# Kernel tuning notes

Measured on AMD Instinct MI355X. Metric: run time of the kernel, lower is better.

The kernel has to match this reference:

```python
"""One inference step of a 2-layer hybrid decoder trunk (YOCO-style dual path).

Layer pattern (DEPTH layers, N_A = DEPTH // 2 pooling layers, then N_B = DEPTH - N_A MLA layers):
  A layer : h += pool_scale * GroupLinear(causal multi-scale mean pool(u) - u),  u = RMSNorm(h)
  B layer : h += MLA(RMSNorm(h)) attending to ONE shared compressed latent + rotary key,
            computed once from the stream after the last A layer (incl. its MLP and PLE add)
  every layer then: h += W2 relu(W1 RMSNorm(h))^2 ;  h += sigmoid(RMSNorm(h) Wg) * (p[i] Wp)
  final RMSNorm.

Inputs:
  x_prompt (BATCH, SEQ, D_MODEL), x_sample (DEC_BATCH, DEC_SEQ, D_MODEL)
  p_prompt (DEPTH, BATCH, SEQ, PLE_DIM), p_sample (DEPTH, DEC_BATCH, DEC_SEQ, PLE_DIM)
  state_pool (N_A, DEC_BATCH, POOL_BUF, D_MODEL): last POOL_BUF normalised pooling inputs
  cache_latent (N_POOL_PAGES, PAGE_SIZE, KV_RANK), cache_krope (N_POOL_PAGES, PAGE_SIZE, QK_ROPE): paged
  page_table (DEC_BATCH, PAST_LEN // PAGE_SIZE) int32, then the weights.

Returns the tuple
  (y_prompt (BATCH, SEQ, D_MODEL),
   y_sample (DEC_BATCH, DEC_SEQ, D_MODEL),
   pool_prompt (N_A, BATCH, POOL_BUF, D_MODEL),
   pool_sample (N_A, DEC_BATCH, POOL_BUF, D_MODEL),
   latent_prompt (BATCH, SEQ, KV_RANK), krope_prompt (BATCH, SEQ, QK_ROPE),
   latent_sample (DEC_BATCH, DEC_SEQ, KV_RANK), krope_sample (DEC_BATCH, DEC_SEQ, QK_ROPE))
"""
import math
import jax, jax.numpy as jnp
from jax import lax

D_MODEL = 1024
BATCH = 2
SEQ = 8192
DEPTH = 2
DEC_BATCH = 128
DEC_SEQ = 8
PAST_LEN = 8192
PAGE_SIZE = 128

N_A = DEPTH // 2
N_B = DEPTH - N_A
POOL_WINDOWS = (2, 4, 8, 16)
POOL_GROUPS = 4
POOL_GC = D_MODEL // POOL_GROUPS
POOL_BUF = max(POOL_WINDOWS) - 1
N_HEADS = D_MODEL // 128
Q_RANK = 3 * D_MODEL // 8
KV_RANK = D_MODEL // 4
QK_NOPE = 128
QK_ROPE = 64
V_DIM = 128
SM_SCALE = 1.0 / math.sqrt(QK_NOPE + QK_ROPE)
ROPE_THETA = 10000.0
D_FF = 4 * D_MODEL
PLE_DIM = 256
Q_BLOCK = 128
NORM_EPS = 1e-6
NEG_INF = -1e30


def _rmsnorm(x, g):
    xf = x.astype(jnp.float32)
    y = xf * lax.rsqrt(jnp.mean(xf * xf, axis=-1, keepdims=True) + NORM_EPS)
    return (y * g.astype(jnp.float32)).astype(x.dtype)


def _rope(x, pos):
    half = x.shape[-1] // 2
    inv_freq = jnp.power(ROPE_THETA, -jnp.arange(half, dtype=jnp.float32) / half)
    ang = pos.astype(jnp.float32)[:, None] * inv_freq[None, :]
    cos = jnp.cos(ang)[:, None, :]
    sin = jnp.sin(ang)[:, None, :]
    xf = x.astype(jnp.float32)
    x1, x2 = xf[..., :half], xf[..., half:]
    return jnp.concatenate([x1 * cos - x2 * sin, x2 * cos + x1 * sin], axis=-1).astype(x.dtype)


def _pool_mixer(u, buf, start_pos, w_grp, scale):
    T = u.shape[1]
    u_ext = jnp.concatenate([buf.astype(u.dtype), u], axis=1)
    cs = jnp.cumsum(u_ext.astype(jnp.float32), axis=1)
    cs = jnp.concatenate([jnp.zeros_like(cs[:, :1]), cs], axis=1)
    end = cs[:, POOL_BUF + 1:POOL_BUF + 1 + T]
    pos = start_pos + jnp.arange(T)
    uf = u.astype(jnp.float32)
    diffs = []
    for g, w in enumerate(POOL_WINDOWS):
        sl = slice(g * POOL_GC, (g + 1) * POOL_GC)
        win = end[..., sl] - cs[:, POOL_BUF + 1 - w:POOL_BUF + 1 - w + T, sl]
        cnt = jnp.minimum(pos + 1, w).astype(jnp.float32)[None, :, None]
        diffs.append(win / cnt - uf[..., sl])
    d = jnp.stack(diffs, axis=2).astype(u.dtype)
    mixed = jnp.einsum('btgc,gcd->btgd', d, w_grp).reshape(u.shape)
    return mixed * scale, u_ext[:, -POOL_BUF:]


def _shared_kv(h, pos, norm_kv, w_dkv, kv_norm):
    ckr = _rmsnorm(h, norm_kv) @ w_dkv
    c = _rmsnorm(ckr[..., :KV_RANK], kv_norm)
    kr = _rope(ckr[..., KV_RANK:][:, :, None, :], pos)[:, :, 0, :]
    return c, kr


def _mla_queries(u, pos, w_dq, q_norm, w_uq, w_uk):
    cq = _rmsnorm(u @ w_dq, q_norm)
    q = jnp.einsum('btr,rhe->bthe', cq, w_uq)
    q_lat = jnp.einsum('bthn,rhn->bthr', q[..., :QK_NOPE], w_uk)
    return q_lat, _rope(q[..., QK_NOPE:], pos)


def _latent_attend(q_lat, q_rope, parts):
    scores = []
    for c, kr, mask in parts:
        s = (jnp.einsum('bqhr,bkr->bhqk', q_lat, c)
             + jnp.einsum('bqhe,bke->bhqk', q_rope, kr)).astype(jnp.float32) * SM_SCALE
        if mask is not None:
            s = jnp.where(mask, s, NEG_INF)
        scores.append(s)
    probs = jax.nn.softmax(jnp.concatenate(scores, axis=-1), axis=-1)
    outs = []
    off = 0
    for c, _, _ in parts:
        n = c.shape[1]
        outs.append(jnp.einsum('bhqk,bkr->bqhr', probs[..., off:off + n].astype(c.dtype), c))
        off += n
    return sum(outs[1:], outs[0])


def _prompt_attention(q_lat, q_rope, c, kr):
    b, S = q_lat.shape[:2]
    nb = S // Q_BLOCK
    k_pos = jnp.arange(S)

    def blk(args):
        ql, qr, qpos = args
        mask = k_pos[None, :] <= qpos[:, None]
        return _latent_attend(ql, qr, [(c, kr, mask)])

    def split(a):
        return jnp.moveaxis(a.reshape((b, nb, Q_BLOCK) + a.shape[2:]), 1, 0)

    out = lax.map(blk, (split(q_lat), split(q_rope), k_pos.reshape(nb, Q_BLOCK)))
    return jnp.moveaxis(out, 0, 1).reshape((b, S) + out.shape[3:])


def _trunk(x, p, pool_state, past_c, past_kr, start_pos, w):
    T = x.shape[1]
    pos = start_pos + jnp.arange(T)
    h = x
    new_pool = []
    c = kr = None
    for i in range(DEPTH):
        u = _rmsnorm(h, w['norm_mix'][i])
        if i < N_A:
            mix, buf = _pool_mixer(u, pool_state[i], start_pos, w['pool_w'][i], w['pool_scale'][i])
            new_pool.append(buf)
        else:
            j = i - N_A
            q_lat, q_rope = _mla_queries(u, pos, w['w_dq'][j], w['q_norm'][j], w['w_uq'][j], w['w_uk'])
            if past_c is None:
                att = _prompt_attention(q_lat, q_rope, c, kr)
            else:
                causal = jnp.arange(T)[None, :] <= jnp.arange(T)[:, None]
                att = _latent_attend(q_lat, q_rope, [(past_c, past_kr, None), (c, kr, causal)])
            o = jnp.einsum('bqhr,rhv->bqhv', att, w['w_uv'])
            mix = jnp.einsum('bqhv,hvd->bqd', o, w['w_o'][j])
        h = h + mix
        a = jax.nn.relu(_rmsnorm(h, w['norm_mlp'][i]) @ w['w_up'][i])
        h = h + (a * a) @ w['w_down'][i]
        gate = jax.nn.sigmoid(_rmsnorm(h, w['norm_ple'][i]) @ w['w_ple_gate'][i])
        h = h + gate * (p[i] @ w['w_ple_proj'][i])
        if i == N_A - 1:
            c, kr = _shared_kv(h, pos, w['norm_kv'], w['w_dkv'], w['kv_norm'])
    return _rmsnorm(h, w['norm_final']), jnp.stack(new_pool), c, kr


def setup_inputs(seed: int = 0) -> dict:
    key = jax.random.key(seed)
    ks = iter(jax.random.split(key, 40))
    f32 = jnp.float32

    def nrm(shape, scale=1.0):
        return jax.random.normal(next(ks), shape, f32) * scale

    def gain(shape):
        return 1.0 + 0.1 * nrm(shape)

    n_pages = PAST_LEN // PAGE_SIZE
    n_pool = (DEC_BATCH * n_pages * 5) // 4
    page_table = jax.random.permutation(next(ks), n_pool)[:DEC_BATCH * n_pages]
    page_table = page_table.reshape(DEC_BATCH, n_pages).astype(jnp.int32)
    return {
        'x_prompt': nrm((BATCH, SEQ, D_MODEL)),
        'x_sample': nrm((DEC_BATCH, DEC_SEQ, D_MODEL)),
        'p_prompt': nrm((DEPTH, BATCH, SEQ, PLE_DIM)),
        'p_sample': nrm((DEPTH, DEC_BATCH, DEC_SEQ, PLE_DIM)),
        'state_pool': nrm((N_A, DEC_BATCH, POOL_BUF, D_MODEL)),
        'cache_latent': nrm((n_pool, PAGE_SIZE, KV_RANK)),
        'cache_krope': nrm((n_pool, PAGE_SIZE, QK_ROPE)),
        'page_table': page_table,
        'norm_mix': gain((DEPTH, D_MODEL)),
        'norm_mlp': gain((DEPTH, D_MODEL)),
        'norm_ple': gain((DEPTH, D_MODEL)),
        'pool_w': nrm((N_A, POOL_GROUPS, POOL_GC, POOL_GC), POOL_GC ** -0.5),
        'pool_scale': gain((N_A, D_MODEL)),
        'norm_kv': gain((D_MODEL,)),
        'w_dkv': nrm((D_MODEL, KV_RANK + QK_ROPE), D_MODEL ** -0.5),
        'kv_norm': gain((KV_RANK,)),
        'w_uk': nrm((KV_RANK, N_HEADS, QK_NOPE), KV_RANK ** -0.5),
        'w_uv': nrm((KV_RANK, N_HEADS, V_DIM), KV_RANK ** -0.5),
        'w_dq': nrm((N_B, D_MODEL, Q_RANK), D_MODEL ** -0.5),
        'q_norm': gain((N_B, Q_RANK)),
        'w_uq': nrm((N_B, Q_RANK, N_HEADS, QK_NOPE + QK_ROPE), Q_RANK ** -0.5),
        'w_o': nrm((N_B, N_HEADS, V_DIM, D_MODEL), (N_HEADS * V_DIM) ** -0.5),
        'w_up': nrm((DEPTH, D_MODEL, D_FF), D_MODEL ** -0.5),
        'w_down': nrm((DEPTH, D_FF, D_MODEL), D_FF ** -0.5),
        'w_ple_gate': nrm((DEPTH, D_MODEL, D_MODEL), D_MODEL ** -0.5),
        'w_ple_proj': nrm((DEPTH, PLE_DIM, D_MODEL), PLE_DIM ** -0.5),
        'norm_final': gain((D_MODEL,)),
    }


def reference(x_prompt, x_sample, p_prompt, p_sample, state_pool, cache_latent, cache_krope, page_table,
              norm_mix, norm_mlp, norm_ple, pool_w, pool_scale, norm_kv, w_dkv, kv_norm, w_uk, w_uv,
              w_dq, q_norm, w_uq, w_o, w_up, w_down, w_ple_gate, w_ple_proj, norm_final):
    w = dict(norm_mix=norm_mix, norm_mlp=norm_mlp, norm_ple=norm_ple, pool_w=pool_w,
             pool_scale=pool_scale, norm_kv=norm_kv, w_dkv=w_dkv, kv_norm=kv_norm, w_uk=w_uk,
             w_uv=w_uv, w_dq=w_dq, q_norm=q_norm, w_uq=w_uq, w_o=w_o, w_up=w_up, w_down=w_down,
             w_ple_gate=w_ple_gate, w_ple_proj=w_ple_proj, norm_final=norm_final)
    zero_pool = jnp.zeros((N_A, x_prompt.shape[0], POOL_BUF, D_MODEL), x_prompt.dtype)
    y_prompt, pool_prompt, latent_prompt, krope_prompt = _trunk(
        x_prompt, p_prompt, zero_pool, None, None, 0, w)
    b = page_table.shape[0]
    n_past = page_table.shape[1] * PAGE_SIZE
    past_c = cache_latent[page_table].reshape(b, n_past, KV_RANK)
    past_kr = cache_krope[page_table].reshape(b, n_past, QK_ROPE)
    y_sample, pool_sample, latent_sample, krope_sample = _trunk(
        x_sample, p_sample, state_pool, past_c, past_kr, PAST_LEN, w)
    return (y_prompt, y_sample, pool_prompt, pool_sample, latent_prompt, krope_prompt, latent_sample, krope_sample)
```

## Files before the change

### kernel.hip

```cpp
#include <hip/hip_runtime.h>
#include <cstdio>
#include <cstdint>

#ifndef MK_N_LAUNCHES
#define MK_N_LAUNCHES 1
#endif

#define GAS __attribute__((address_space(1)))
#define LAS __attribute__((address_space(3)))
typedef unsigned short bf16_t;
typedef short bf16x8 __attribute__((ext_vector_type(8)));
typedef float f32x4 __attribute__((ext_vector_type(4)));
typedef float f32x16 __attribute__((ext_vector_type(16)));
typedef unsigned u32x2 __attribute__((ext_vector_type(2)));
typedef unsigned u32x4 __attribute__((ext_vector_type(4)));

constexpr int D = 1024, FF = 4096, PLE = 256, SEQ = 8192, NBATCH = 2, DB = 128, DS = 8;
constexpr int MP = NBATCH * SEQ;
constexpr int MS = DB * DS;
constexpr int M = MP + MS;
constexpr int KVR = 256, ROPE = 64, QR = 384, NH = 8, NOPE = 128, VD = 128, QH = NOPE + ROPE;
constexpr int NDKVQ = 768;
constexpr int PAST = 8192, PAGE = 128, NPG = PAST / PAGE;
constexpr float EPS = 1e-6f;
// ... 60 lines not shown
__device__ __forceinline__ float bf2f(unsigned short b) { return __builtin_bit_cast(float, ((unsigned)b) << 16); }
__device__ __forceinline__ f32x4 unpk4(u32x2 w) { f32x4 r; r.x = __builtin_bit_cast(float, w.x << 16); r.y = __builtin_bit_cast(float, w.x & 0xffff0000u); r.z = __builtin_bit_cast(float, w.y << 16); r.w = __builtin_bit_cast(float, w.y & 0xffff0000u); return r; }
__device__ __forceinline__ bf16x8 pack8(const float* v) { u32x4 w; w.x = pk2(v[0], v[1]); w.y = pk2(v[2], v[3]); w.z = pk2(v[4], v[5]); w.w = pk2(v[6], v[7]); return __builtin_bit_cast(bf16x8, w); }
__device__ __forceinline__ bf16x8 pack8v(f32x4 a, f32x4 b) { u32x4 w; w.x = pk2(a.x, a.y); w.y = pk2(a.z, a.w); w.z = pk2(b.x, b.y); w.w = pk2(b.z, b.w); return __builtin_bit_cast(bf16x8, w); }
__device__ __forceinline__ float wave_sum(float v) {
#pragma unroll
    for (int o = 1; o < 64; o <<= 1) v += __shfl_xor(v, o);
    return v;
}
__device__ __forceinline__ int crow(int r, int hi) { return (r & 3) + 8 * (r >> 2) + 4 * hi; }
#define LDS_WAIT() asm volatile("s_waitcnt lgkmcnt(0)" ::: "memory")
#define VM_WAIT() asm volatile("s_waitcnt vmcnt(0)" ::: "memory")

#define XB_TMO      128
#define XB_XCNT(j)  (256  + 64 * (j))
#define XB_XSUB(j)  (1280 + 64 * (j))
#define XB_XGEN(j)  (2304 + 64 * (j))
#define XB_TOP      3328
#define XB_TOPGEN   3392
#define XCD_BAR_WORDS 3456
#define XB_SPIN_CAP (1u << 18)
__device__ __forceinline__ unsigned xb_ld(unsigned* p)              { return __hip_atomic_load(p, __ATOMIC_RELAXED, __HIP_MEMORY_SCOPE_AGENT); }
__device__ __forceinline__ unsigned xb_add(unsigned* p, unsigned v) { return __hip_atomic_fetch_add(p, v, __ATOMIC_RELAXED, __HIP_MEMORY_SCOPE_AGENT); }
__device__ __forceinline__ unsigned xb_xcc_id() { return (unsigned)__builtin_amdgcn_s_getreg((3 << 11) | 20) & 0xFu; }
#define XB_SPIN(cond, bar) do { unsigned _sp = 0; while (cond) { __builtin_amdgcn_s_sleep(1); \
    if ((++_sp & 255u) == 0u) { if (xb_ld(&(bar)[XB_TMO])) break; if (_sp > XB_SPIN_CAP) { atomicAdd(&(bar)[XB_TMO], 1u); break; } } } } while (0)
struct XcdBarrier { unsigned* bar; unsigned x; volatile LAS unsigned* st; };
__device__ __forceinline__ XcdBarrier xcd_barrier_post(unsigned* bar, volatile LAS unsigned* st) {
    XcdBarrier b; b.bar = bar; b.x = xb_xcc_id(); b.st = st;
    if (threadIdx.x == 0) (void)xb_add(&bar[XB_XCNT(b.x)], 1u);
    return b;
}
__device__ __forceinline__ void xcd_barrier_complete(unsigned* bar, unsigned x, unsigned& nloc, unsigned& nx) {
    const unsigned G = gridDim.x * gridDim.y * gridDim.z;
    unsigned sum, cnt, mine, sp = 0u;
    for (;;) {
        sum = 0u; cnt = 0u; mine = 0u;
#pragma unroll
        for (unsigned j = 0; j < 16; ++j) { const unsigned c = xb_ld(&bar[XB_XCNT(j)]); sum += c; cnt += (c > 0u) ? 1u : 0u; mine = (j == x) ? c : mine; }
        if (sum == G) break;
        __builtin_amdgcn_s_sleep(1);
        if ((++sp & 255u) == 0u) { if (xb_ld(&bar[XB_TMO])) break; if (sp > XB_SPIN_CAP) { atomicAdd(&bar[XB_TMO], 1u); break; } }
    }
    nloc = mine > 0u ? mine : 1u; nx = cnt > 0u ? cnt : 1u;
}
__device__ __forceinline__ void xcd_barrier(const XcdBarrier& b) {
    asm volatile("s_waitcnt vmcnt(0)" ::: "memory");
    __syncthreads();
    if (threadIdx.x == 0) {
        unsigned* bar = b.bar;
        __builtin_amdgcn_s_waitcnt(0);
        unsigned nloc = b.st[0], nx = b.st[1];
        if (nloc == 0u) { xcd_barrier_complete(bar, b.x, nloc, nx); b.st[0] = nloc; b.st[1] = nx; }
        const unsigned old = xb_add(&bar[XB_XSUB(b.x)], 1u);
        const unsigned gen = old / nloc;
        if (old + 1u == (gen + 1u) * nloc) {
            __builtin_amdgcn_fence(__ATOMIC_RELEASE, "agent");
            asm volatile("s_waitcnt vmcnt(0)" ::: "memory");
            const unsigned og = xb_add(&bar[XB_TOP], 1u);
            const unsigned tg = og / nx;
            if (og + 1u == (tg + 1u) * nx) xb_add(&bar[XB_TOPGEN], 1u);
            else XB_SPIN(xb_ld(&bar[XB_TOPGEN]) == tg, bar);
            __builtin_amdgcn_fence(__ATOMIC_ACQUIRE, "agent");
            xb_add(&bar[XB_XGEN(b.x)], 1u);
            asm volatile("s_waitcnt vmcnt(0)" ::: "memory");
        } else {
            XB_SPIN(xb_ld(&bar[XB_XGEN(b.x)]) == gen, bar);
            __builtin_amdgcn_fence(__ATOMIC_ACQUIRE, "agent");
            asm volatile("s_waitcnt vmcnt(0)" ::: "memory");
        }
    }
    __syncthreads();
}

namespace pg8 {
constexpr int BM = 256, BK = 64, HALF = 128, HTB = HALF * BK * 2, STAGE_BYTES = 8 * HTB, NXCD = 8, WGM = 8;
__host__ __device__ __forceinline__ int lds_byte(int r, int c) { const int st = (r >> 4) * 2 + (c >> 5), rr = r & 15, cc = c & 31, ob = rr * 64 + cc * 2; return st * 1024 + (ob ^ (((ob >> 9) & 1) << 5)); }
__host__ __device__ __forceinline__ int perm32(int rho) { const int n = rho >> 4, i = rho & 15; return 8 * (i >> 2) + 4 * n + (i & 3); }
__host__ __device__ __forceinline__ void stage_rc(int b, int& R, int& C) { const int st = b / 1024, sb = b % 1024, swz = sb ^ (((sb >> 9) & 1) << 5); R = (st >> 1) * 16 + swz / 64; C = (st & 1) * 32 + (swz % 64) / 2; }
struct Unit { int pm, pn; };
struct Gemm { const bf16_t* A; const bf16_t* Bt; int M, N, K, lda, apn; };
struct StaticOrder {
    int nM, nN, nwg, G, c;
    __device__ void init(int M, int N, int G_, int c_) { nM = M / BM; nN = N / BM; nwg = nM * nN; G = G_; c = c_; }
    __device__ bool next(int i, Unit& u) const {
        const long L = (long)i * G + c; if (L >= nwg) return false;
        int wgid = (int)L; { const int q = nwg / NXCD, r = nwg % NXCD, xcd = wgid % NXCD, off = wgid / NXCD; wgid = (xcd < r ? xcd * (q + 1) : r * (q + 1) + (xcd - r) * q) + off; }
        const int nig = WGM * nN, gid = wgid / nig, fm = gid * WGM, gsz = (nM - fm) < WGM ? (nM - fm) : WGM;
        u.pm = fm + ((wgid % nig) % gsz); u.pn = (wgid % nig) / gsz; return true;
    }
};
template <class Epi>
__device__ __forceinline__ void gemm_phase(LAS unsigned char* lds, const Gemm g, const StaticOrder& S, const Epi& E) {
    const int tid = threadIdx.x, wid = __builtin_amdgcn_readfirstlane(tid >> 6), lane = tid & 63, wr = wid >> 2, wc = wid & 3, fr = lane & 15, fq = lane >> 4;
    const int K = g.K, nt = K / BK, lda = g.lda;
    unsigned voffA[2], voffB[2];
#pragma unroll
    for (int i = 0; i < 2; ++i) { int R, C; stage_rc(tid * 16 + i * 8192, R, C);
        const int Rb = Epi::PERM ? ((R & ~31) + perm32(R & 31)) : R;
        voffA[i] = (unsigned)(R * lda + C) * 2u; voffB[i] = (unsigned)(Rb * K + C) * 2u; }
    const size_t kstep = (size_t)(BK * 2);
    const size_t hstepA = (size_t)HALF * lda * 2, hstepB = (size_t)HALF * K * 2;
    const size_t tstepA = 2 * hstepA, tstepB = 2 * hstepB, pnA = (size_t)g.apn * 2;
    const unsigned ldsw = (unsigned)wid * 1024u;
    const int aoff = lds_byte(wr * 64 + fr, fq * 8), boff = lds_byte(wc * 32 + fr, fq * 8);
#define PG8_SA(b, h) (((b) * 2 + (h)) * HTB)
#define PG8_SB(b, h) ((4 + (b) * 2 + (h)) * HTB)
#define PG8_STAGE(bufoff, gbase, voff) do { _Pragma("unroll") for (int _i = 0; _i < 2; ++_i) \
        __builtin_amdgcn_global_load_lds((const unsigned*)((const char*)(gbase) + (voff)[_i]), (LAS unsigned*)(lds + (bufoff) + ldsw + _i * 8192), 16, 0, 0); } while (0)
#define PG8_LDA(dst, b, h) do { _Pragma("unroll") for (int m = 0; m < 4; ++m) _Pragma("unroll") for (int k = 0; k < 2; ++k) dst[m][k] = *(const LAS bf16x8*)(lds + PG8_SA(b, h) + aoff + m * 2048 + k * 1024); } while (0)
#define PG8_LDB(dst, b, h) do { _Pragma("unroll") for (int n = 0; n < 2; ++n) _Pragma("unroll") for (int k = 0; k < 2; ++k) dst[n][k] = *(const LAS bf16x8*)(lds + PG8_SB(b, h) + boff + n * 2048 + k * 1024); } while (0)
#define PG8_MMA(ai, bj, At, Bt) do { __builtin_amdgcn_s_setprio(1); _Pragma("unroll") for (int m = 0; m < 4; ++m) _Pragma("unroll") for (int n = 0; n < 2; ++n) _Pragma("unroll") for (int k = 0; k < 2; ++k) \
        acc[ai][bj][m][n] = __builtin_amdgcn_mfma_f32_16x16x32_bf16(Bt[n][k], At[m][k], acc[ai][bj][m][n], 0, 0, 0); __builtin_amdgcn_s_setprio(0); } while (0)
#define PG8_WAIT_V(n) asm volatile("s_waitcnt vmcnt(" #n ")" ::: "memory")
#define PG8_WAIT_L(n) asm volatile("s_waitcnt lgkmcnt(" #n ")" ::: "memory")
#define PG8_BAR __builtin_amdgcn_s_barrier()
#define PG8_SCHED __builtin_amdgcn_sched_barrier(0)
    Unit cur, nxt; int ui = 0;
    if (!S.next(0, cur)) return;
    f32x4 acc[2][2][4][2];
#pragma unroll
    for (int a = 0; a < 2; ++a)
#pragma unroll
        for (int b = 0; b < 2; ++b)
#pragma unroll
            for (int m = 0; m < 4; ++m)
#pragma unroll
                for (int n = 0; n < 2; ++n) acc[a][b][m][n] = (f32x4){0.f, 0.f, 0.f, 0.f};
    bf16x8 At[4][2], B0[2][2], B1[2][2];
    const char* cA = (const char*)g.A + (size_t)cur.pm * tstepA + (size_t)cur.pn * pnA; const char* cB = (const char*)g.Bt + (size_t)cur.pn * tstepB;
    PG8_STAGE(PG8_SB(0, 0), cB, voffB); PG8_STAGE(PG8_SB(0, 1), cB + hstepB, voffB); PG8_STAGE(PG8_SA(0, 0), cA, voffA); PG8_STAGE(PG8_SA(0, 1), cA + hstepA, voffA);
    if (wr == 1) PG8_BAR;
    PG8_WAIT_V(2); PG8_BAR;
    PG8_STAGE(PG8_SB(1, 0), cB + kstep, voffB); PG8_STAGE(PG8_SA(1, 0), cA + kstep, voffA); PG8_STAGE(PG8_SB(1, 1), cB + hstepB + kstep, voffB);
    PG8_WAIT_V(6); PG8_BAR;
    for (;;) {
        const bool has_next = S.next(ui + 1, nxt);
        const char* nA = has_next ? (const char*)g.A + (size_t)nxt.pm * tstepA + (size_t)nxt.pn * pnA : cA; const char* nB = has_next ? (const char*)g.Bt + (size_t)nxt.pn * tstepB : cB;
#pragma unroll 1
        for (int t = 0; t < nt; t += 2) {
            const bool last = (t == nt - 2);
            const char* a1 = cA + (size_t)(t + 1) * kstep;
            const char* a2 = last ? nA : cA + (size_t)(t + 2) * kstep; const char* b2 = last ? nB : cB + (size_t)(t + 2) * kstep;
            const char* a3 = a2 + kstep; const char* b3 = b2 + kstep;
            PG8_LDB(B0, 0, 0); PG8_LDB(B1, 0, 1); PG8_SCHED; PG8_LDA(At, 0, 0); PG8_STAGE(PG8_SA(1, 1), a1 + hstepA, voffA);
            PG8_WAIT_V(8); PG8_WAIT_L(0); PG8_BAR; PG8_MMA(0, 0, At, B0); PG8_MMA(0, 1, At, B1); PG8_BAR; PG8_SCHED;
            PG8_LDA(At, 0, 1); PG8_STAGE(PG8_SB(0, 0), b2, voffB); PG8_STAGE(PG8_SB(0, 1), b2 + hstepB, voffB); PG8_STAGE(PG8_SA(0, 0), a2, voffA);
            PG8_WAIT_V(8); PG8_WAIT_L(0); PG8_BAR; PG8_MMA(1, 0, At, B0); PG8_MMA(1, 1, At, B1); PG8_BAR; PG8_SCHED;
            PG8_LDB(B0, 1, 0); PG8_LDB(B1, 1, 1); PG8_SCHED; PG8_LDA(At, 1, 0); PG8_STAGE(PG8_SA(0, 1), a2 + hstepA, voffA);
            PG8_WAIT_V(8); PG8_WAIT_L(0); PG8_BAR; PG8_MMA(0, 0, At, B0); PG8_MMA(0, 1, At, B1); PG8_BAR; PG8_SCHED;
            PG8_LDA(At, 1, 1); PG8_STAGE(PG8_SB(1, 0), b3, voffB); PG8_STAGE(PG8_SB(1, 1), b3 + hstepB, voffB); PG8_STAGE(PG8_SA(1, 0), a3, voffA);
            PG8_WAIT_V(8); PG8_WAIT_L(0); PG8_BAR; PG8_MMA(1, 0, At, B0); PG8_MMA(1, 1, At, B1); PG8_BAR; PG8_SCHED;
        }
        if (wr == 0) PG8_BAR;
        E(acc, cur, wr, wc, fr, fq);
        if (!has_next) break;
#pragma unroll
        for (int a = 0; a < 2; ++a)
#pragma unroll
            for (int b = 0; b < 2; ++b)
#pragma unroll
                for (int m = 0; m < 4; ++m)
#pragma unroll
                    for (int n = 0; n < 2; ++n) acc[a][b][m][n] = (f32x4){0.f, 0.f, 0.f, 0.f};
        cur = nxt; cA = nA; cB = nB; ++ui;
        if (wr == 1) PG8_BAR;
    }
    PG8_WAIT_V(0);
// ... 693 lines not shown
#define SEAM(k) do { if (IN(k) && IN((k) + 1)) xcd_barrier(bar); } while (0)
#define SEAM2(k, kn) do { if (IN(k) && IN(kn)) xcd_barrier(bar); } while (0)
    const int gw = vcu * 8 + wave, NGW = G * 8;
    const int gtid = vcu * 512 + tid, NGT = G * 512;

#define wpool ((bf16_t*)(ws + WS_WPOOL))
#define wup ((bf16_t*)(ws + WS_WUP))
#define wdown ((bf16_t*)(ws + WS_WDOWN))
#define wgate ((bf16_t*)(ws + WS_WGATE))
#define wproj ((bf16_t*)(ws + WS_WPROJ))
#define wdkvq ((bf16_t*)(ws + WS_WDKVQ))
#define wuq ((bf16_t*)(ws + WS_WUQ))
#define wukt ((bf16_t*)(ws + WS_WUKT))
#define wuvt ((bf16_t*)(ws + WS_WUVT))
#define wukb ((bf16_t*)(ws + WS_WUKB))
#define wo ((bf16_t*)(ws + WS_WO))
#define cs ((float*)(ws + WS_CS))
#define rstd0 ((float*)(ws + WS_RSTD0))
#define dbuf ((bf16_t*)(ws + WS_DBUF))
#define pb ((bf16_t*)(ws + WS_PB))
#define hbA ((bf16_t*)(ws + WS_HBA))
#define hbB ((bf16_t*)(ws + WS_HBB))
#define ssq ((float*)(ws + WS_SSQ))
#define abuf ((bf16_t*)(ws + WS_ABUF))
#define proj ((bf16_t*)(ws + WS_PROJ))
#define raw ((float*)(ws + WS_RAW))
#define cb ((bf16_t*)(ws + WS_CB))
#define krbs ((bf16_t*)(ws + WS_KRBS))
#define cqb ((bf16_t*)(ws + WS_CQB))
#define rstdq ((float*)(ws + WS_RSTDQ))
#define qbuf ((bf16_t*)(ws + WS_QBUF))
#define qs ((bf16_t*)(ws + WS_QS))
#define kfull ((bf16_t*)(ws + WS_KFULL))
#define vt ((bf16_t*)(ws + WS_VT))
#define obuf ((bf16_t*)(ws + WS_OBUF))
    constexpr size_t SSQ_V = (size_t)M * 16;

    if (IN(0)) {
        LAS float* scr = (LAS float*)(lds + wave * 16384);
        int it = gw;
#define TI(W_, ks_, K_, N_, WT_, ro_) { const int n_items = ((K_) / 64) * ((N_) / 32); for (; it < n_items; it += NGW) transpose_item(W_, ks_, K_, N_, WT_, ro_, scr, it, lane); it -= n_items; }
        TI(P.in[I_POOLW] + 0 * 65536, nullptr, 256, 256, wpool, 0) TI(P.in[I_POOLW] + 1 * 65536, nullptr, 256, 256, wpool, 256)
        TI(P.in[I_POOLW] + 2 * 65536, nullptr, 256, 256, wpool, 512) TI(P.in[I_POOLW] + 3 * 65536, nullptr, 256, 256, wpool, 768)
        TI(P.in[I_WUP], P.in[I_NMLP], D, FF, wup, 0) TI(P.in[I_WUP] + (size_t)D * FF, P.in[I_NMLP] + D, D, FF, wup + (size_t)FF * D, 0)
        TI(P.in[I_WDOWN], nullptr, FF, D, wdown, 0) TI(P.in[I_WDOWN] + (size_t)D * FF, nullptr, FF, D, wdown + (size_t)FF * D, 0)
        TI(P.in[I_WGATE], P.in[I_NPLE], D, D, wgate, 0) TI(P.in[I_WGATE] + (size_t)D * D, P.in[I_NPLE] + D, D, D, wgate + (size_t)D * D, 0)
        TI(P.in[I_WPROJ], nullptr, PLE, D, wproj, 0) TI(P.in[I_WPROJ] + (size_t)PLE * D, nullptr, PLE, D, wproj + (size_t)PLE * D, 0)
        TI(P.in[I_WDKV], P.in[I_NKV], D, 320, wdkvq, 0) TI(P.in[I_WDQ], P.in[I_NMIX] + D, D, QR, wdkvq, 320)
        { const int n_items = (QR / 64) * (NH * QH / 32); for (; it < n_items; it += NGW) transpose_item<true>(P.in[I_WUQ], P.in[I_QN], QR, NH * QH, wuq, 0, scr, it, lane); it -= n_items; }
        TI(P.in[I_WUK], nullptr, KVR, 1024, wukt, 0) TI(P.in[I_WUV], nullptr, KVR, 1024, wuvt, 0)
        TI(P.in[I_WO], nullptr, D, D, wo, 0)
#undef TI
        for (int i = gtid; i < 64 * D / 8; i += NGT) *(u32x4*)(wdkvq + (size_t)704 * D + (size_t)i * 8) = (u32x4){0u, 0u, 0u, 0u};
        for (int i = gtid; i < 256 * 1024 / 8; i += NGT) { const f32x4 a = *(const f32x4*)(P.in[I_WUK] + (size_t)i * 8), c = *(const f32x4*)(P.in[I_WUK] + (size_t)i * 8 + 4); *(bf16x8*)(wukb + (size_t)i * 8) = pack8v(a, c); }
        for (int i = gtid; i < NPOS * 32; i += NGT) { const int pos = i >> 5, f = i & 31; const double inv = exp2(-(double)f * (13.287712379549449 / 32.0)); const double ang = (double)pos * inv;
            double sn, cn; sincos(ang, &sn, &cn); cs[(size_t)pos * 64 + f] = (float)cn; cs[(size_t)pos * 64 + 32 + f] = (float)sn; }
        for (int i = gtid; i < 2 * M * PLE / 8; i += NGT) { const int li = i / (M * PLE / 8), r8 = i % (M * PLE / 8); const size_t e = (size_t)r8 * 8; const int row = (int)(e / PLE), c = (int)(e % PLE);
            const float* src = row < MP ? P.in[I_PP] + ((size_t)li * MP + row) * PLE + c : P.in[I_PS] + ((size_t)li * MS + (row - MP)) * PLE + c;
            *(bf16x8*)(pb + ((size_t)li * M + row) * PLE + c) = pack8v(*(const f32x4*)src, *(const f32x4*)(src + 4)); }
        for (int row0 = gw; row0 < M; row0 += 2 * NGW) {
            f32x4 v[2][4];
#pragma unroll
            for (int rr = 0; rr < 2; ++rr) { const int row = row0 + rr * NGW; if (row < M) { const float* xr = row < MP ? P.in[I_XP] + (size_t)row * D : P.in[I_XS] + (size_t)(row - MP) * D;
#pragma unroll
                for (int j = 0; j < 4; ++j) v[rr][j] = ((const f32x4*)xr)[lane + 64 * j]; } }
#pragma unroll
            for (int rr = 0; rr < 2; ++rr) { const int row = row0 + rr * NGW; if (row < M) {
                float s = 0.f;
#pragma unroll
                for (int j = 0; j < 4; ++j) s += (v[rr][j].x * v[rr][j].x + v[rr][j].y * v[rr][j].y) + (v[rr][j].z * v[rr][j].z + v[rr][j].w * v[rr][j].w);
                const float rstd = 1.0f / sqrtf(wave_sum(s) * (1.0f / D) + EPS);
                if (lane == 0) rstd0[row] = rstd;
                float* po = nullptr;
                if (row < MP) { const int b = row >> 13, t = row & (SEQ - 1); if (t >= SEQ - 15) po = out + O_PP + ((size_t)b * 15 + (t - (SEQ - 15))) * D; }
                else { const int rs_ = row - MP, b = rs_ >> 3, t = rs_ & 7; po = out + O_PS + ((size_t)b * 15 + 7 + t) * D; }
                if (po) {
#pragma unroll
                    for (int j = 0; j < 4; ++j) { const f32x4 gn = ((const f32x4*)P.in[I_NMIX])[lane + 64 * j]; ((f32x4*)po)[lane + 64 * j] = v[rr][j] * rstd * gn; } }
            } }
        }
        for (int i = gtid; i < DB * 7 * D / 4; i += NGT) { const int b = i / (7 * D / 4), r = (i / (D / 4)) % 7, c = i % (D / 4);
            ((f32x4*)(out + O_PS + ((size_t)b * 15 + r) * D))[c] = ((const f32x4*)(P.in[I_SPOOL] + ((size_t)b * 15 + 8 + r) * D))[c]; }
    }
    SEAM(0);
    if (IN(1)) {
        for (int it = gw; it < (MP / 16) * 2; it += NGW) {
            const int chunk = it >> 1, hs = it & 1, row0 = chunk * 16, t0 = row0 & (SEQ - 1);
            const float rv = (lane < 31 && t0 - 15 + lane >= 0) ? rstd0[row0 - 15 + lane] : 0.f;
            const int rvb = __builtin_bit_cast(int, rv);
            const float* xr = P.in[I_XP] + (size_t)row0 * D; bf16_t* dr = dbuf + (size_t)row0 * D;
            if (hs == 0) { pool_chunk<2>(xr, rvb, *(const f32x4*)(P.in[I_NMIX] + 4 * lane), 4 * lane, t0, dr);
                           pool_chunk<16>(xr, rvb, *(const f32x4*)(P.in[I_NMIX] + 768 + 4 * lane), 768 + 4 * lane, t0, dr); }
            else         { pool_chunk<4>(xr, rvb, *(const f32x4*)(P.in[I_NMIX] + 256 + 4 * lane), 256 + 4 * lane, t0, dr);
                           pool_chunk<8>(xr, rvb, *(const f32x4*)(P.in[I_NMIX] + 512 + 4 * lane), 512 + 4 * lane, t0, dr); }
        }
        for (int row = MP + gw; row < M; row += NGW) {
            const bool isp = row < MP; const int t = isp ? (row & (SEQ - 1)) : ((row - MP) & 7); const int bs = isp ? 0 : ((row - MP) >> 3);
            const float* sp = P.in[I_SPOOL] + (size_t)bs * 15 * D;
            const float* xr = isp ? P.in[I_XP] + (size_t)row * D : P.in[I_XS] + (size_t)(row - MP) * D;
            const float rv = (lane < 16 && t - lane >= 0) ? rstd0[row - lane] : 0.f;
#pragma unroll
            for (int j = 0; j < 4; ++j) {
                const int w = 2 << j; const int col = 256 * j + 4 * lane;
                const f32x4 gn = *(const f32x4*)(P.in[I_NMIX] + col);
                const f32x4 u0 = *(const f32x4*)(xr + col) * __shfl(rv, 0); f32x4 sum = u0, hist = {0.f, 0.f, 0.f, 0.f};
#pragma unroll
                for (int i = 1; i < w; ++i) { const int tt = t - i; const float ri = __shfl(rv, i);
                    if (tt >= 0) sum += *(const f32x4*)(xr - (size_t)i * D + col) * ri;
                    else if (!isp) hist += *(const f32x4*)(sp + (size_t)(15 + tt) * D + col); }
                const float cnt = isp ? (float)((t + 1) < w ? (t + 1) : w) : (float)w;
                const f32x4 dd = (sum * gn + hist) / cnt - u0 * gn;
                u32x2 o; o.x = pk2(dd.x, dd.y); o.y = pk2(dd.z, dd.w);
                *(u32x2*)(dbuf + (size_t)row * D + col) = o;
            }
        }
    }
    SEAM(1);
    if (IN(2)) {
#ifndef SUBM
#define SUBM 7
#endif
        { SgH<0> E{P.in[I_XS], P.in[I_POOLSC], nullptr, nullptr, nullptr, hbA, ssq + 0 * SSQ_V};
          for (int u = vcu; u < 256; u += G) sg_gemm<4, 1>(lds, dbuf + (size_t)MP * D, D, 256, wpool, 256, u, E, tid, wave, lane); }
        { SgBf E{proj, D};
          for (int u = vcu; u < 256; u += G) sg_gemm<4, 1>(lds, pb + (size_t)MP * PLE, PLE, 0, wproj, PLE, u, E, tid, wave, lane); }
        { SgBf E{proj + (size_t)M * D, D};
          for (int u = vcu; u < 256; u += G) sg_gemm<4, 1>(lds, pb + (size_t)(M + MP) * PLE, PLE, 0, wproj + (size_t)PLE * D, PLE, u, E, tid, wave, lane); }
        if (SUBM & 1) { pg8::Gemm g{dbuf, wpool, MP, D, 256, D, 256}; pg8::StaticOrder S; S.init(MP, D, G, bx);
          EpiH<0> E{P.in[I_XP], P.in[I_XS], P.in[I_POOLSC], nullptr, nullptr, nullptr, hbA, ssq + 0 * SSQ_V};
          pg8::gemm_phase(lds, g, S, E); }
        if (SUBM & 2) { pg8::Gemm g{pb, wproj, MP, D, PLE, PLE, 0}; pg8::StaticOrder S; S.init(MP, D, G, bx);
          EpiBf E{proj, D};
          pg8::gemm_phase(lds, g, S, E); }
        if (SUBM & 4) { pg8::Gemm g{pb + (size_t)M * PLE, wproj + (size_t)PLE * D, MP, D, PLE, PLE, 0}; pg8::StaticOrder S; S.init(MP, D, G, bx);
          EpiBf E{proj + (size_t)M * D, D};
          pg8::gemm_phase(lds, g, S, E); }
    }
    SEAM(2);
    if (IN(3)) {
        { SgUp E{ssq + 0 * SSQ_V, abuf}; for (int u = vcu; u < 256; u += G) sg_gemm<4, 4>(lds, hbA + (size_t)MP * D, D, 0, wup, D, u, E, tid, wave, lane); }
        pg8::Gemm g{hbA, wup, MP, FF, D, D, 0}; pg8::StaticOrder S; S.init(MP, FF, G, bx); EpiUp E{ssq + 0 * SSQ_V, abuf}; pg8::gemm_phase(lds, g, S, E); }
    SEAM(3);
    if (IN(4)) {
        { SgH<1> E{nullptr, nullptr, nullptr, nullptr, hbA, hbB, ssq + 1 * SSQ_V}; for (int u = vcu; u < 256; u += G) sg_gemm<4, 1>(lds, abuf + (size_t)MP * FF, FF, 0, wdown, FF, u, E, tid, wave, lane); }
        pg8::Gemm g{abuf, wdown, MP, D, FF, FF, 0}; pg8::StaticOrder S; S.init(MP, D, G, bx);
        EpiH<1> E{nullptr, nullptr, nullptr, nullptr, nullptr, hbA, hbB, ssq + 1 * SSQ_V}; pg8::gemm_phase(lds, g, S, E); }
    SEAM(4);
    if (IN(5)) {
        { SgH<2> E{nullptr, nullptr, ssq + 1 * SSQ_V, proj, hbB, hbA, ssq + 2 * SSQ_V}; for (int u = vcu; u < 256; u += G) sg_gemm<4, 1>(lds, hbB + (size_t)MP * D, D, 0, wgate, D, u, E, tid, wave, lane); }
        pg8::Gemm g{hbB, wgate, MP, D, D, D, 0}; pg8::StaticOrder S; S.init(MP, D, G, bx);
        EpiH<2> E{nullptr, nullptr, nullptr, ssq + 1 * SSQ_V, proj, hbB, hbA, ssq + 2 * SSQ_V}; pg8::gemm_phase(lds, g, S, E); }
    SEAM(5);
    if (IN(6)) {
        pg8::Gemm g{hbA, wdkvq, M, NDKVQ, D, D, 0}; pg8::StaticOrder S; S.init(M, NDKVQ, G, bx); EpiF32<1> E{raw, NDKVQ, ssq + 2 * SSQ_V}; pg8::gemm_phase(lds, g, S, E); }
    SEAM(6);
    if (IN(7)) {
        const f32x4 kvn = ((const f32x4*)P.in[I_KVN])[lane];
        for (int row0 = 2 * gw; row0 < M; row0 += 2 * NGW) {
            f32x4 c4[2], k1[2], k2[2], cn_[2], sn_[2]; f32x2 q2[2][3];
            const int l8 = lane & 7, hh = lane >> 3;
#pragma unroll
            for (int e = 0; e < 2; ++e) { const int row = row0 + e; const float* rr = raw + (size_t)row * NDKVQ;
                const int pos = row < MP ? (row & (SEQ - 1)) : PAST + ((row - MP) & 7);
                c4[e] = ((const f32x4*)rr)[lane];
                k1[e] = *(const f32x4*)(rr + 256 + 4 * l8); k2[e] = *(const f32x4*)(rr + 288 + 4 * l8);
                cn_[e] = *(const f32x4*)(cs + (size_t)pos * 64 + 4 * l8); sn_[e] = *(const f32x4*)(cs + (size_t)pos * 64 + 32 + 4 * l8);
#pragma unroll
                for (int k = 0; k < 3; ++k) q2[e][k] = *(const f32x2*)(rr + 320 + 2 * lane + 128 * k); }
#pragma unroll
            for (int e = 0; e < 2; ++e) { const int row = row0 + e; const bool isp = row < MP;
                const float sc = wave_sum((c4[e].x * c4[e].x + c4[e].y * c4[e].y) + (c4[e].z * c4[e].z + c4[e].w * c4[e].w));
                const float rc = 1.0f / sqrtf(sc * (1.0f / KVR) + EPS);
                const f32x4 cn = c4[e] * rc * kvn;
                float* lo_ = isp ? out + O_LP + (size_t)row * KVR : out + O_LS + (size_t)(row - MP) * KVR;
                ((f32x4*)lo_)[lane] = cn;
                { u32x2 o; o.x = pk2(cn.x, cn.y); o.y = pk2(cn.z, cn.w); ((u32x2*)(cb + (size_t)row * KVR))[lane] = o; }
                const f32x4 o1 = k1[e] * cn_[e] - k2[e] * sn_[e], o2 = k2[e] * cn_[e] + k1[e] * sn_[e];
                u32x2 w1, w2; w1.x = pk2(o1.x, o1.y); w1.y = pk2(o1.z, o1.w); w2.x = pk2(o2.x, o2.y); w2.y = pk2(o2.z, o2.w);
                if (hh == 0) { float* ko = isp ? out + O_KP + (size_t)row * ROPE : out + O_KS + (size_t)(row - MP) * ROPE; *(f32x4*)(ko + 4 * l8) = o1; *(f32x4*)(ko + 32 + 4 * l8) = o2;
                    if (!isp) { bf16_t* kd = krbs + (size_t)(row - MP) * ROPE; *(u32x2*)(kd + 4 * l8) = w1; *(u32x2*)(kd + 32 + 4 * l8) = w2; } }
                if (isp) { const int b = row >> 13, t = row & (SEQ - 1); bf16_t* kd = kfull + ((size_t)(b * NH + hh) * SEQ + t) * QH + NOPE; *(u32x2*)(kd + 4 * l8) = w1; *(u32x2*)(kd + 32 + 4 * l8) = w2; }
                float s = 0.f;
#pragma unroll
                for (int k = 0; k < 3; ++k) s += q2[e][k].x * q2[e][k].x + q2[e][k].y * q2[e][k].y;
                s = wave_sum(s);
                if (lane == 0) rstdq[row] = 1.0f / sqrtf(s * (1.0f / QR) + EPS);
#pragma unroll
                for (int k = 0; k < 3; ++k) *(unsigned*)(cqb + (size_t)row * QR + 2 * lane + 128 * k) = pk2(q2[e][k].x, q2[e][k].y); }
        }
    }
    SEAM(7);
    if (IN(8)) {
        if (SUBM & 1) { pg8::Gemm g{cqb, wuq, M, NH * QH, QR, QR, 0}; pg8::StaticOrder S; S.init(M, NH * QH, G, bx); EpiQ E{rstdq, cs, qbuf, qs}; pg8::gemm_phase(lds, g, S, E); }
        if (SUBM & 2) { pg8::Gemm g{cb, wukt, MP, 1024, KVR, KVR, 0}; pg8::StaticOrder S; S.init(MP, 1024, G, (bx + 128) % G); EpiKup E{kfull}; pg8::gemm_phase(lds, g, S, E); }
        if (SUBM & 4) { pg8::Gemm g{wuvt, cb, 1024, MP, KVR, KVR, 0}; pg8::StaticOrder S; S.init(1024, MP, G, (bx + 128) % G); EpiVup E{vt}; pg8::gemm_phase(lds, g, S, E); }
    }
    SEAM2(8, 10);
    if (IN(10)) {
        const bool sfirst = (bx >> 3) & 1;
        if (sfirst) for (int it = vcu; it < 2 * DB; it += G) sattn_item(P, it >> 1, it & 1, lds, tid, wave, lane);
        for (int u = vcu; u < 256; u += G) {
            const int bh = u >> 4, p = u & 15;
            attn_prompt_unit(qbuf, kfull, vt, obuf, bh >> 3, bh & 7, 31 - p, lds, tid, wave, lane);
            attn_prompt_unit(qbuf, kfull, vt, obuf, bh >> 3, bh & 7, p, lds, tid, wave, lane);
        }
        if (!sfirst) for (int it = vcu; it < 2 * DB; it += G) sattn_item(P, it >> 1, it & 1, lds, tid, wave, lane);
    }
    SEAM2(10, 12);
    if (IN(12)) {
        { SgH<1> E{nullptr, nullptr, nullptr, nullptr, hbA, hbB, ssq + 3 * SSQ_V}; const SgALoadComb AL{(const float*)(ws + WS_PART), (const float*)(ws + WS_ML)};
          for (int u = vcu; u < 256; u += G) sg_gemm_l<4, 1>(lds, AL, 0, wo, D, u, E, tid, wave, lane); }
// ... 94 lines not shown
```

Measured before the change: 1.667 ms.

## Fuse multi-scale pooling into the pooling GEMM phase and drop a grid barrier

Removes the separate pooling phase and its grid-wide seam. Each workgroup now computes the pooled-difference rows it will consume right before its own GEMM tile, for both the sample and prompt paths, guarded by a local barrier. This saves one global synchronisation and improves locality of the freshly written tile. The cost is that pooling work is now tied to the GEMM tile schedule, with possible load imbalance and less parallelism. The window selection is now per column-group tile and must stay consistent with the StaticOrder mapping.

```diff
diff --git a/kernel.hip b/kernel.hip
--- a/kernel.hip
+++ b/kernel.hip
@@ -166,8 +166,8 @@
 struct Gemm { const bf16_t* A; const bf16_t* Bt; int M, N, K, lda, apn; };
 struct StaticOrder {
     int nM, nN, nwg, G, c;
-    __device__ void init(int M, int N, int G_, int c_) { nM = M / BM; nN = N / BM; nwg = nM * nN; G = G_; c = c_; }
-    __device__ bool next(int i, Unit& u) const {
+    __device__ __forceinline__ void init(int M, int N, int G_, int c_) { nM = M / BM; nN = N / BM; nwg = nM * nN; G = G_; c = c_; }
+    __device__ __forceinline__ bool next(int i, Unit& u) const {
         const long L = (long)i * G + c; if (L >= nwg) return false;
         int wgid = (int)L; { const int q = nwg / NXCD, r = nwg % NXCD, xcd = wgid % NXCD, off = wgid / NXCD; wgid = (xcd < r ? xcd * (q + 1) : r * (q + 1) + (xcd - r) * q) + off; }
         const int nig = WGM * nN, gid = wgid / nig, fm = gid * WGM, gsz = (nM - fm) < WGM ? (nM - fm) : WGM;
@@ -1027,51 +1027,48 @@
         for (int i = gtid; i < DB * 7 * D / 4; i += NGT) { const int b = i / (7 * D / 4), r = (i / (D / 4)) % 7, c = i % (D / 4);
             ((f32x4*)(out + O_PS + ((size_t)b * 15 + r) * D))[c] = ((const f32x4*)(P.in[I_SPOOL] + ((size_t)b * 15 + 8 + r) * D))[c]; }
     }
-    SEAM(0);
-    if (IN(1)) {
-        for (int it = gw; it < (MP / 16) * 2; it += NGW) {
-            const int chunk = it >> 1, hs = it & 1, row0 = chunk * 16, t0 = row0 & (SEQ - 1);
-            const float rv = (lane < 31 && t0 - 15 + lane >= 0) ? rstd0[row0 - 15 + lane] : 0.f;
-            const int rvb = __builtin_bit_cast(int, rv);
-            const float* xr = P.in[I_XP] + (size_t)row0 * D; bf16_t* dr = dbuf + (size_t)row0 * D;
-            if (hs == 0) { pool_chunk<2>(xr, rvb, *(const f32x4*)(P.in[I_NMIX] + 4 * lane), 4 * lane, t0, dr);
-                           pool_chunk<16>(xr, rvb, *(const f32x4*)(P.in[I_NMIX] + 768 + 4 * lane), 768 + 4 * lane, t0, dr); }
-            else         { pool_chunk<4>(xr, rvb, *(const f32x4*)(P.in[I_NMIX] + 256 + 4 * lane), 256 + 4 * lane, t0, dr);
-                           pool_chunk<8>(xr, rvb, *(const f32x4*)(P.in[I_NMIX] + 512 + 4 * lane), 512 + 4 * lane, t0, dr); }
-        }
-        for (int row = MP + gw; row < M; row += NGW) {
-            const bool isp = row < MP; const int t = isp ? (row & (SEQ - 1)) : ((row - MP) & 7); const int bs = isp ? 0 : ((row - MP) >> 3);
-            const float* sp = P.in[I_SPOOL] + (size_t)bs * 15 * D;
-            const float* xr = isp ? P.in[I_XP] + (size_t)row * D : P.in[I_XS] + (size_t)(row - MP) * D;
-            const float rv = (lane < 16 && t - lane >= 0) ? rstd0[row - lane] : 0.f;
-#pragma unroll
-            for (int j = 0; j < 4; ++j) {
-                const int w = 2 << j; const int col = 256 * j + 4 * lane;
-                const f32x4 gn = *(const f32x4*)(P.in[I_NMIX] + col);
-                const f32x4 u0 = *(const f32x4*)(xr + col) * __shfl(rv, 0); f32x4 sum = u0, hist = {0.f, 0.f, 0.f, 0.f};
-#pragma unroll
-                for (int i = 1; i < w; ++i) { const int tt = t - i; const float ri = __shfl(rv, i);
-                    if (tt >= 0) sum += *(const f32x4*)(xr - (size_t)i * D + col) * ri;
-                    else if (!isp) hist += *(const f32x4*)(sp + (size_t)(15 + tt) * D + col); }
-                const float cnt = isp ? (float)((t + 1) < w ? (t + 1) : w) : (float)w;
-                const f32x4 dd = (sum * gn + hist) / cnt - u0 * gn;
-                u32x2 o; o.x = pk2(dd.x, dd.y); o.y = pk2(dd.z, dd.w);
-                *(u32x2*)(dbuf + (size_t)row * D + col) = o;
-            }
-        }
-    }
-    SEAM(1);
+    SEAM2(0, 2);
     if (IN(2)) {
 #ifndef SUBM
 #define SUBM 7
 #endif
         { SgH<0> E{P.in[I_XS], P.in[I_POOLSC], nullptr, nullptr, nullptr, hbA, ssq + 0 * SSQ_V};
-          for (int u = vcu; u < 256; u += G) sg_gemm<4, 1>(lds, dbuf + (size_t)MP * D, D, 256, wpool, 256, u, E, tid, wave, lane); }
+          for (int u = vcu; u < 256; u += G) {
+              const int mt = u >> 4, gq = (u & 15) >> 2, w = 2 << gq, col = 256 * gq + 4 * lane, bs = mt * 8 + wave;
+              const float* sp = P.in[I_SPOOL] + (size_t)bs * 15 * D; const float* xs0 = P.in[I_XS] + (size_t)(bs * DS) * D;
+              const float rv = (lane < DS) ? rstd0[MP + bs * DS + lane] : 0.f;
+              const f32x4 gn = *(const f32x4*)(P.in[I_NMIX] + col);
+#pragma unroll
+              for (int t = 0; t < DS; ++t) {
+                  const f32x4 u0 = *(const f32x4*)(xs0 + (size_t)t * D + col) * __shfl(rv, t); f32x4 sum = u0, hist = {0.f, 0.f, 0.f, 0.f};
+#pragma unroll
+                  for (int i = 1; i < 16; ++i) if (i < w) { const int tt = t - i;
+                      if (tt >= 0) sum += *(const f32x4*)(xs0 + (size_t)tt * D + col) * __shfl(rv, tt >= 0 ? tt : 0);
+                      else hist += *(const f32x4*)(sp + (size_t)(15 + tt) * D + col); }
+                  const f32x4 dd = (sum * gn + hist) / (float)w - u0 * gn;
+                  u32x2 o; o.x = pk2(dd.x, dd.y); o.y = pk2(dd.z, dd.w);
+                  *(u32x2*)(dbuf + (size_t)(MP + bs * DS + t) * D + col) = o;
+              }
+              asm volatile("s_waitcnt vmcnt(0)" ::: "memory"); __syncthreads();
+              sg_gemm<4, 1>(lds, dbuf + (size_t)MP * D, D, 256, wpool, 256, u, E, tid, wave, lane); } }
         { SgBf E{proj, D};
           for (int u = vcu; u < 256; u += G) sg_gemm<4, 1>(lds, pb + (size_t)MP * PLE, PLE, 0, wproj, PLE, u, E, tid, wave, lane); }
         { SgBf E{proj + (size_t)M * D, D};
           for (int u = vcu; u < 256; u += G) sg_gemm<4, 1>(lds, pb + (size_t)(M + MP) * PLE, PLE, 0, wproj + (size_t)PLE * D, PLE, u, E, tid, wave, lane); }
         if (SUBM & 1) { pg8::Gemm g{dbuf, wpool, MP, D, 256, D, 256}; pg8::StaticOrder S; S.init(MP, D, G, bx);
+          {
+            pg8::Unit uu;
+            for (int i = 0; S.next(i, uu); ++i) {
+#pragma unroll 1
+                for (int cc = 0; cc < 2; ++cc) {
+                    const int row0 = uu.pm * 256 + (2 * wave + cc) * 16, t0 = row0 & (SEQ - 1), col = 256 * uu.pn + 4 * lane;
+                    const float rv = (lane < 31 && t0 - 15 + lane >= 0) ? rstd0[row0 - 15 + lane] : 0.f;
+                    const int rvb = __builtin_bit_cast(int, rv);
+                    const float* xr = P.in[I_XP] + (size_t)row0 * D; bf16_t* dr = dbuf + (size_t)row0 * D; const f32x4 gn = *(const f32x4*)(P.in[I_NMIX] + col);
+                    if (uu.pn == 0) pool_chunk<2>(xr, rvb, gn, col, t0, dr); else if (uu.pn == 1) pool_chunk<4>(xr, rvb, gn, col, t0, dr);
+                    else if (uu.pn == 2) pool_chunk<8>(xr, rvb, gn, col, t0, dr); else pool_chunk<16>(xr, rvb, gn, col, t0, dr);
+                } }
+            asm volatile("s_waitcnt vmcnt(0)" ::: "memory"); __syncthreads(); }
           EpiH<0> E{P.in[I_XP], P.in[I_XS], P.in[I_POOLSC], nullptr, nullptr, nullptr, hbA, ssq + 0 * SSQ_V};
           pg8::gemm_phase(lds, g, S, E); }
         if (SUBM & 2) { pg8::Gemm g{pb, wproj, MP, D, PLE, PLE, 0}; pg8::StaticOrder S; S.init(MP, D, G, bx);
```

Result: no change. 1.653 ms (-0.8%).
